# Optimization experiments

Hardware: AMD Instinct MI355X
Metric: run time of the kernel (lower is better)

The kernel has to match this reference:

```python
import math
import jax
import jax.numpy as jnp
from jax import lax

D_MODEL = 2048
BATCH = 8
SEQ = 2048
DEPTH = 2

GRID_W = 64
CTX_LEN = 256
HEAD_DIM = 128
N_MIXERS = 4
GROUP_HEADS = D_MODEL // HEAD_DIM // N_MIXERS
GROUP_WIDTH = GROUP_HEADS * HEAD_DIM
MIX_WIDTH = N_MIXERS * GROUP_WIDTH
GQA_HEADS = GROUP_HEADS
GQA_KV_HEADS = GROUP_HEADS // 2
NA_HEADS = GROUP_HEADS
WIN_ROWS = 8
WIN_COLS = 16
DIFF_HEADS = GROUP_HEADS
DIFF_QK_DIM = HEAD_DIM // 2
SWA_HEADS = GROUP_HEADS
SWA_KV_HEADS = GROUP_HEADS // 2
WINDOW = 128
Q_BLOCK = 128
MLP_HIDDEN = 4 * D_MODEL
N_MOD = 6
ROPE_THETA = 10000.0
NORM_EPS = 1e-6
NEG_INF = -1e30
PROJ_HEADS = (GQA_HEADS, GQA_KV_HEADS, GQA_KV_HEADS, NA_HEADS, NA_HEADS, NA_HEADS, 2 * DIFF_HEADS, 2 * DIFF_HEADS, DIFF_HEADS, SWA_HEADS, SWA_KV_HEADS, SWA_KV_HEADS)
PROJ_DIMS = (HEAD_DIM, HEAD_DIM, HEAD_DIM, HEAD_DIM, HEAD_DIM, HEAD_DIM, DIFF_QK_DIM, DIFF_QK_DIM, HEAD_DIM, HEAD_DIM, HEAD_DIM, HEAD_DIM)
PROJ_WIDTH = sum(h * d for h, d in zip(PROJ_HEADS, PROJ_DIMS))


def rms_norm(x, g):
    xf = x.astype(jnp.float32)
    y = xf * lax.rsqrt(jnp.mean(xf * xf, axis=-1, keepdims=True) + NORM_EPS)
    return (y * g.astype(jnp.float32)).astype(x.dtype)


def modulate(h, shift, scale):
    return h * (1 + scale) + shift


def axial_rope(n_tok, dim):
    t = jnp.arange(n_tok)
    row = (t // GRID_W).astype(jnp.float32)
    col = (t % GRID_W).astype(jnp.float32)
    n_freq = dim // 4
    inv_freq = ROPE_THETA ** (-jnp.arange(n_freq, dtype=jnp.float32) / n_freq)
    ang = jnp.concatenate([row[:, None] * inv_freq, col[:, None] * inv_freq], axis=-1)
    return jnp.cos(ang), jnp.sin(ang)


def apply_rope(x, cos, sin):
    xf = x.astype(jnp.float32).reshape(*x.shape[:-1], -1, 2)
    x0, x1 = xf[..., 0], xf[..., 1]
    c = cos[None, :, None, :]
    s = sin[None, :, None, :]
    return jnp.stack([x0 * c - x1 * s, x0 * s + x1 * c], axis=-1).reshape(x.shape).astype(x.dtype)


def split_heads(p):
    parts, start = [], 0
    for h, d in zip(PROJ_HEADS, PROJ_DIMS):
        parts.append(p[..., start:start + h * d].reshape(*p.shape[:-1], h, d))
        start += h * d
    return parts


def to_blocks(a, size):
    b, s = a.shape[:2]
    return jnp.swapaxes(a.reshape(b, s // size, size, *a.shape[2:]), 0, 1)


def from_blocks(a):
    nb, b, size = a.shape[:3]
    return jnp.swapaxes(a, 0, 1).reshape(b, nb * size, *a.shape[3:])


def gqa_attend(q, k, v, bias=None, sink=None):
    b, nq, h, d = q.shape
    hkv = k.shape[2]
    g = h // hkv
    qg = q.reshape(b, nq, hkv, g, d)
    s = jnp.einsum('bqhgd,bkhd->bhgqk', qg, k).astype(jnp.float32) * (d ** -0.5)
    if bias is not None:
        s = s + bias
    if sink is not None:
        sk = jnp.broadcast_to(sink.astype(jnp.float32).reshape(1, hkv, g, 1, 1), s.shape[:-1] + (1,))
        p = jax.nn.softmax(jnp.concatenate([s, sk], axis=-1), axis=-1)[..., :-1]
    else:
        p = jax.nn.softmax(s, axis=-1)
    o = jnp.einsum('bhgqk,bkhd->bqhgd', p.astype(v.dtype), v)
    return o.reshape(b, nq, h * v.shape[-1])


def mixer_global_gqa(q, k, v, qc, kc, vc, gq, gk, cos, sin, with_ctx):
    q = apply_rope(rms_norm(q, gq), cos, sin)
    k = apply_rope(rms_norm(k, gk), cos, sin)
    kc = rms_norm(kc, gk)
    k_all = jnp.concatenate([k, kc], axis=1)
    v_all = jnp.concatenate([v, vc], axis=1)
    out = from_blocks(lax.map(lambda qb: gqa_attend(qb, k_all, v_all), to_blocks(q, Q_BLOCK)))
    out_c = gqa_attend(rms_norm(qc, gq), kc, vc) if with_ctx else None
    return out, out_c


def mixer_neighbourhood(q, k, v, qc, kc, vc, rpb, with_ctx):
    b, s, h, d = q.shape
    rows = s // GRID_W
    wr = min(WIN_ROWS, rows)
    wc = min(WIN_COLS, GRID_W)
    n_nb = wr * wc
    scale = d ** -0.5
    k_grid = k.reshape(b, rows, GRID_W, h, d)
    v_grid = v.reshape(b, rows, GRID_W, h, d)
    col = jnp.arange(GRID_W)
    col_idx = jnp.clip(col - wc // 2, 0, GRID_W - wc)[:, None] + jnp.arange(wc)[None, :]
    dcol = col_idx - col[:, None] + WIN_COLS - 1

    def row_block(args):
        r, qr = args
        r_start = jnp.clip(r - wr // 2, 0, rows - wr)
        kr = lax.dynamic_slice_in_dim(k_grid, r_start, wr, axis=1)[:, :, col_idx]
        vr = lax.dynamic_slice_in_dim(v_grid, r_start, wr, axis=1)[:, :, col_idx]
        drow = r_start + jnp.arange(wr) - r + WIN_ROWS - 1
        bias = rpb[:, drow[None, :, None], dcol[:, None, :]].astype(jnp.float32)
        s_nb = jnp.einsum('bqhd,biqjhd->bhqij', qr, kr).astype(jnp.float32) * scale + bias[None]
        s_cx = jnp.einsum('bqhd,bkhd->bhqk', qr, kc).astype(jnp.float32) * scale
        p = jax.nn.softmax(jnp.concatenate([s_nb.reshape(b, h, GRID_W, n_nb), s_cx], axis=-1), axis=-1).astype(v.dtype)
        o = (jnp.einsum('bhqij,biqjhd->bqhd', p[..., :n_nb].reshape(b, h, GRID_W, wr, wc), vr)
             + jnp.einsum('bhqk,bkhd->bqhd', p[..., n_nb:], vc))
        return o.reshape(b, GRID_W, h * d)

    out = from_blocks(lax.map(row_block, (jnp.arange(rows), to_blocks(q, GRID_W))))
    out_c = gqa_attend(qc, kc, vc) if with_ctx else None
    return out, out_c


def diff_attend(q, k, v, lam):
    s = jnp.einsum('bqhd,bkhd->bhqk', q, k).astype(jnp.float32) * (q.shape[-1] ** -0.5)
    a = jax.nn.softmax(s, axis=-1)
    p = (a[:, 0::2] - lam * a[:, 1::2]).astype(v.dtype)
    return jnp.einsum('bhqk,bkhd->bqhd', p, v)


def mixer_diff(q, k, v, qc, kc, vc, lq1, lk1, lq2, lk2, gsub, lam_init, cos, sin, with_ctx):
    f32 = jnp.float32
    lam = (jnp.exp(jnp.sum(lq1.astype(f32) * lk1.astype(f32)))
           - jnp.exp(jnp.sum(lq2.astype(f32) * lk2.astype(f32))) + lam_init)
    q = apply_rope(q, cos, sin)
    k = apply_rope(k, cos, sin)
    k_all = jnp.concatenate([k, kc], axis=1)
    v_all = jnp.concatenate([v, vc], axis=1)

    def post(o):
        return (rms_norm(o, gsub) * (1 - lam_init)).reshape(o.shape[0], o.shape[1], -1)

    out = from_blocks(lax.map(lambda qb: post(diff_attend(qb, k_all, v_all, lam)), to_blocks(q, Q_BLOCK)))
    out_c = post(diff_attend(qc, kc, vc, lam)) if with_ctx else None
    return out, out_c


def mixer_window_gqa(q, k, v, qc, kc, vc, sink, cos, sin, with_ctx):
    b, s = q.shape[:2]
    span = Q_BLOCK + 2 * WINDOW
    q = apply_rope(q, cos, sin)
    k = apply_rope(k, cos, sin)
    pad = ((0, 0), (WINDOW, WINDOW), (0, 0), (0, 0))
    k_pad = jnp.pad(k, pad)
    v_pad = jnp.pad(v, pad)
    ctx_bias = jnp.zeros((Q_BLOCK, kc.shape[1]), jnp.float32)

    def block(args):
        i, qb = args
        start = i * Q_BLOCK
        kb = lax.dynamic_slice_in_dim(k_pad, start, span, axis=1)
        vb = lax.dynamic_slice_in_dim(v_pad, start, span, axis=1)
        q_pos = start + jnp.arange(Q_BLOCK)
        k_pos = start - WINDOW + jnp.arange(span)
        valid = (k_pos[None, :] >= 0) & (k_pos[None, :] < s) & (jnp.abs(q_pos[:, None] - k_pos[None, :]) <= WINDOW)
        bias = jnp.concatenate([jnp.where(valid, 0.0, NEG_INF), ctx_bias], axis=-1)
        return gqa_attend(qb, jnp.concatenate([kb, kc], axis=1), jnp.concatenate([vb, vc], axis=1), bias=bias, sink=sink)

    out = from_blocks(lax.map(block, (jnp.arange(s // Q_BLOCK), to_blocks(q, Q_BLOCK))))
    out_c = gqa_attend(qc, kc, vc, sink=sink) if with_ctx else None
    return out, out_c


def squared_relu_mlp(h, w_up, w_down):
    return jnp.square(jax.nn.relu(h @ w_up)) @ w_down


def setup_inputs(seed: int = 0) -> dict:
    key = jax.random.key(seed)
    ks = iter(jax.random.split(key, 24))

    def nrm(shape, scale=1.0):
        return jax.random.normal(next(ks), shape, jnp.float32) * scale

    def gain(shape):
        return 1.0 + 0.1 * nrm(shape)

    L = DEPTH
    return {
        'x': nrm((BATCH, SEQ, D_MODEL)),
        'c': nrm((BATCH, D_MODEL)),
        'ctx': nrm((BATCH, CTX_LEN, D_MODEL)),
        'c_ctx': nrm((D_MODEL,)),
        'g_mix': gain((L, D_MODEL)),
        'g_mlp': gain((L, D_MODEL)),
        'w_mod': nrm((L, D_MODEL, N_MOD * D_MODEL), 0.5 * D_MODEL ** -0.5),
        'b_mod': nrm((L, N_MOD * D_MODEL), 0.02),
        'w_in': nrm((L, D_MODEL, PROJ_WIDTH), D_MODEL ** -0.5),
        'w_out': nrm((L, MIX_WIDTH, D_MODEL), MIX_WIDTH ** -0.5),
        'gqa_gq': gain((L, HEAD_DIM)),
        'gqa_gk': gain((L, HEAD_DIM)),
        'na_rpb': nrm((L, NA_HEADS, 2 * WIN_ROWS - 1, 2 * WIN_COLS - 1), 0.1),
        'diff_lq1': nrm((L, DIFF_QK_DIM), 0.1),
        'diff_lk1': nrm((L, DIFF_QK_DIM), 0.1),
        'diff_lq2': nrm((L, DIFF_QK_DIM), 0.1),
        'diff_lk2': nrm((L, DIFF_QK_DIM), 0.1),
        'diff_gsub': gain((L, HEAD_DIM)),
        'swa_sink': nrm((L, SWA_HEADS), 0.5),
        'w_up': nrm((L, D_MODEL, MLP_HIDDEN), D_MODEL ** -0.5),
        'w_down': nrm((L, MLP_HIDDEN, D_MODEL), MLP_HIDDEN ** -0.5),
        'g_final': gain((D_MODEL,)),
    }


def reference(x, c, ctx, c_ctx, g_mix, g_mlp, w_mod, b_mod, w_in, w_out, gqa_gq, gqa_gk, na_rpb,
              diff_lq1, diff_lk1, diff_lq2, diff_lk2, diff_gsub, swa_sink, w_up, w_down, g_final):
    b, s, _ = x.shape
    cos_h, sin_h = axial_rope(s, HEAD_DIM)
    cos_d, sin_d = axial_rope(s, DIFF_QK_DIM)
    cond_x = jax.nn.silu(c)
    cond_c = jax.nn.silu(c_ctx)
    for l in range(DEPTH):
        with_ctx = l < DEPTH - 1
        mod_x = (cond_x @ w_mod[l] + b_mod[l]).reshape(b, N_MOD, 1, D_MODEL)
        mod_c = (cond_c @ w_mod[l] + b_mod[l]).reshape(N_MOD, 1, D_MODEL)
        hx = modulate(rms_norm(x, g_mix[l]), mod_x[:, 0], mod_x[:, 1])
        hc = modulate(rms_norm(ctx, g_mix[l]), mod_c[0], mod_c[1])
        (aq, ak, av, bq, bk, bv, cq, ck, cv, dq, dk, dv) = split_heads(hx @ w_in[l])
        (aqc, akc, avc, bqc, bkc, bvc, cqc, ckc, cvc, dqc, dkc, dvc) = split_heads(hc @ w_in[l])
        oa, oa_c = mixer_global_gqa(aq, ak, av, aqc, akc, avc, gqa_gq[l], gqa_gk[l], cos_h, sin_h, with_ctx)
        ob, ob_c = mixer_neighbourhood(bq, bk, bv, bqc, bkc, bvc, na_rpb[l], with_ctx)
        oc, oc_c = mixer_diff(cq, ck, cv, cqc, ckc, cvc, diff_lq1[l], diff_lk1[l], diff_lq2[l], diff_lk2[l],
                              diff_gsub[l], 0.8 - 0.6 * math.exp(-0.3 * l), cos_d, sin_d, with_ctx)
        od, od_c = mixer_window_gqa(dq, dk, dv, dqc, dkc, dvc, swa_sink[l], cos_h, sin_h, with_ctx)
        x = x + mod_x[:, 2] * (jnp.concatenate([oa, ob, oc, od], axis=-1) @ w_out[l])
        x = x + mod_x[:, 5] * squared_relu_mlp(modulate(rms_norm(x, g_mlp[l]), mod_x[:, 3], mod_x[:, 4]), w_up[l], w_down[l])
        if with_ctx:
            ctx = ctx + mod_c[2] * (jnp.concatenate([oa_c, ob_c, oc_c, od_c], axis=-1) @ w_out[l])
            ctx = ctx + mod_c[5] * squared_relu_mlp(modulate(rms_norm(ctx, g_mlp[l]), mod_c[3], mod_c[4]), w_up[l], w_down[l])
    return rms_norm(x, g_final)
```

## Files before the change

kernel.hip:

```cpp
#include <hip/hip_runtime.h>
#include <hip/hip_cooperative_groups.h>
#include <cstdio>
#include <cstdint>
namespace cg = cooperative_groups;

constexpr int DM = 2048, NB = 8, SEQ = 2048, CTXL = 256, PW = 5120, HID = 8192, HIDP = HID + 64  , NMOD = 6, MODW = NMOD * DM;
constexpr int MX = NB * SEQ, MC = NB * CTXL, MT = MX + MC;
constexpr float NORM_EPS = 1e-6f;
constexpr int NWAVES = 8, NTHREADS = 512;
constexpr int LDS_BYTES = 147456;
constexpr size_t WIN_B = (size_t)PW * DM * 2, WOUT_B = (size_t)DM * DM * 2, WUP_B = (size_t)HID * DM * 2, WDN_B = (size_t)DM * HIDP * 2, WL_B = WIN_B + WOUT_B + WUP_B + WDN_B;
constexpr size_t WS_WT = 1u << 20;
constexpr size_t WS_MOD = WS_WT + 2 * WL_B;
constexpr size_t MOD_B = (size_t)2 * 9 * MODW * 4;
constexpr size_t WS_ROPE = WS_MOD + MOD_B;
constexpr size_t ROPE_B = (size_t)2048 * 64 * 4 * 2 + (size_t)2048 * 32 * 4 * 2;
constexpr size_t WS_X = WS_ROPE + ROPE_B;
constexpr size_t X_B = (size_t)MT * DM * 4;
constexpr size_t WS_H0 = WS_X + X_B;
constexpr size_t H0_B = (size_t)MT * DM * 2;
constexpr size_t WS_BIG = WS_H0 + H0_B;
constexpr size_t BIG_B = (size_t)MT * HIDP * 2;
constexpr size_t WS_P = WS_BIG, P_B = (size_t)MT * PW * 2;
constexpr size_t WS_AO = WS_P + P_B, AO_B = (size_t)MT * DM * 2;
// ... 489 lines not shown
}
__device__ __forceinline__ int v_st(int k, int c) { const int kk = (k & ~0xC) | ((k & 4) << 1) | ((k & 8) >> 1); return ((kk >> 3) * 4 + (c >> 5)) * 512 + ((kk & 7) * 32 + (c & 31)) * 2; }
__device__ __forceinline__ int v_rd_base(int lane) { return ((lane & 3) << 3) | (((lane >> 2) & 3) << 6) | (((lane >> 4) & 1) << 5) | (((lane >> 5) & 1) << 8); }
constexpr int v_rd_off(int d0, int ks, int half) { return d0 * 512 + ks * 4096 + half * 2048; }
template <int OFF> __device__ __forceinline__ s16x4 tr_read(int vb) {
  s16x4 r; asm volatile("ds_read_b64_tr_b16 %0, %1 offset:%2" : "=&v"(r) : "v"(vb), "i"(OFF) : "memory"); return r;
}
template <int D0> __device__ __forceinline__ void pv_one(f32x16& od, int vb, bf16x8 pa0, bf16x8 pa1, bf16x8 pa2, bf16x8 pa3) {
  const s16x4 l0 = tr_read<v_rd_off(D0, 0, 0)>(vb), h0 = tr_read<v_rd_off(D0, 0, 1)>(vb), l1 = tr_read<v_rd_off(D0, 1, 0)>(vb), h1 = tr_read<v_rd_off(D0, 1, 1)>(vb);
  const s16x4 l2 = tr_read<v_rd_off(D0, 2, 0)>(vb), h2 = tr_read<v_rd_off(D0, 2, 1)>(vb), l3 = tr_read<v_rd_off(D0, 3, 0)>(vb), h3 = tr_read<v_rd_off(D0, 3, 1)>(vb);
  asm volatile("s_waitcnt lgkmcnt(0)" ::: "memory"); SBAR();
#define PK(L, H) (bf16x8){L[0], L[1], L[2], L[3], H[0], H[1], H[2], H[3]}
  od = __builtin_amdgcn_mfma_f32_32x32x16_bf16(pa0, PK(l0, h0), od, 0, 0, 0);
  od = __builtin_amdgcn_mfma_f32_32x32x16_bf16(pa1, PK(l1, h1), od, 0, 0, 0);
  od = __builtin_amdgcn_mfma_f32_32x32x16_bf16(pa2, PK(l2, h2), od, 0, 0, 0);
  od = __builtin_amdgcn_mfma_f32_32x32x16_bf16(pa3, PK(l3, h3), od, 0, 0, 0);
#undef PK
}
__device__ __forceinline__ void pv_d0(f32x16* o, int vb, bf16x8 pa0, bf16x8 pa1, bf16x8 pa2, bf16x8 pa3) {
  pv_one<0>(o[0], vb, pa0, pa1, pa2, pa3); pv_one<1>(o[1], vb, pa0, pa1, pa2, pa3); pv_one<2>(o[2], vb, pa0, pa1, pa2, pa3); pv_one<3>(o[3], vb, pa0, pa1, pa2, pa3);
}
struct AttnUnit {
  const bf16* Q; const bf16* K; const bf16* V; bf16* O;
  int ctx_row0, lat_row0, nctx, nt;
  int qpos0, kpos0;
  float C, thr_raw;
  int nsub, sub;
  float lam, post;
  const float* gsub;
  float sink; int has_sink;
  const float* rpb;
  float* stash;
};
#ifndef B_PIPE
#define B_PIPE 0
#endif
#ifndef ATT_SDEPTH
#define ATT_SDEPTH 1
#endif
#ifndef ATT_SDEPTH_FULL
#define ATT_SDEPTH_FULL 1
#endif
#ifndef ATT_SDEPTH_HALF
#define ATT_SDEPTH_HALF 2
#endif
constexpr int LDK = 128, LDO = 2048;
constexpr int SHM_V = 16384, SHM_K = 16384;
constexpr int ATT_WS_OFF = 2 * SHM_V + 2 * SHM_K, ATT_RPB_OFF = ATT_WS_OFF + NW_ * 64 * 4, ATT_LDS = ATT_RPB_OFF + 2048;

template <int MODE>
__device__ __forceinline__ void mask_tile(f32x16& p0, f32x16& p1, int j, const AttnUnit& u, int wid, int r32, int hi, const float* rpbL) {
  if (MODE == 0) return;
  if (j < u.nctx) return;
  int qi = u.qpos0 + wid * 32 + r32; asm volatile("" : "+v"(qi));
  if (MODE == 2) {
    const int kb = u.kpos0 + (j - u.nctx) * 64 + 4 * hi - qi;
#pragma unroll
    for (int r = 0; r < 16; ++r) { const int d0 = kb + (r & 3) + 8 * (r >> 2), d1 = d0 + 32;
      p0[r] = (d0 <= 128 && d0 >= -128) ? p0[r] : -1e30f; p1[r] = (d1 <= 128 && d1 >= -128) ? p1[r] : -1e30f; }
  } else {
    const int i = (u.kpos0 >> 6) + (j - u.nctx);
    const int qr_ = qi >> 6, qc = qi & 63;
    int rs = qr_ - 4; rs = rs < 0 ? 0 : (rs > 24 ? 24 : rs);
    int cs = qc - 8; cs = cs < 0 ? 0 : (cs > 48 ? 48 : cs);
    const bool rowok = (i >= rs) && (i < rs + 8);
    const int bbase = (i - qr_ + 7) * 31 + 15 - qc;
#pragma unroll
    for (int r = 0; r < 16; ++r) { const int c0 = (r & 3) + 8 * (r >> 2) + 4 * hi, c1 = c0 + 32;
        const bool ok0 = rowok && (unsigned)(c0 - cs) < 16u, ok1 = rowok && (unsigned)(c1 - cs) < 16u;
        const float b0 = rpbL[ok0 ? bbase + c0 : 0], b1 = rpbL[ok1 ? bbase + c1 : 0];
        p0[r] = ok0 ? p0[r] + b0 : -1e30f; p1[r] = ok1 ? p1[r] + b1 : -1e30f;
        if (r & 1) __builtin_amdgcn_sched_barrier(0); }
  }
}

#ifdef USE_SGB
#define SGB_QK() do { _Pragma("unroll") for (int i_ = 0; i_ < (FULL ? 16 : 8); ++i_) { __builtin_amdgcn_sched_group_barrier(0x008, 1, 0); __builtin_amdgcn_sched_group_barrier(0x100, 1, 0); __builtin_amdgcn_sched_group_barrier(0x002, SGB_NV, 0); } } while (0)
#else
#define SGB_QK() do { } while (0)
#endif
#ifndef SGB_NV
#define SGB_NV 6
#endif
template <int MODE, bool FULL>
__device__ __forceinline__ void attn_unit(const AttnUnit& u, char* lds) {
  using St = Stage<bf16>;
  constexpr int SDEPTH = (MODE == 0) ? (FULL ? ATT_SDEPTH_FULL : ATT_SDEPTH_HALF) : ATT_SDEPTH;
  int tid = threadIdx.x; asm volatile("" : "+v"(tid));
  const int wid = tid >> 6, lane = tid & 63, r32 = lane & 31, hi = lane >> 5;
  bf16* V_lds = (bf16*)lds; bf16* K_lds = (bf16*)(lds + 2 * SHM_V);
  float* ws = (float*)(lds + ATT_WS_OFF) + wid * 64; float* li_l = ws; float* al_l = ws + 32;
  float* rpbL = (float*)(lds + ATT_RPB_OFF);
#ifdef T3
  const float C = 0.1275174f, thr_raw = 90.5f;
#else
  const float C = u.C, thr_raw = u.thr_raw;
#endif
  __syncthreads();
  if (MODE == 1) { if (tid < 465) rpbL[tid] = u.rpb[tid] * 11.313708498984761f; }
  const int sr = tid >> 4, sc = (tid & 15) * 8, vst0 = v_st(sr, sc), vst1 = v_st(32 + sr, sc);
  const int vb0 = (int)(uintptr_t)V_lds + v_rd_base(lane);
  const unsigned kvoff = (unsigned)(sr * LDK + sc);
  const int NT = u.nt;
#define TROW(j) ((j) < u.nctx ? u.ctx_row0 + (j) * 64 : u.lat_row0 + ((j) - u.nctx) * 64)
  const int sub = u.sub; {
  float m_reg = -1e29f, l_reg = 0; f32x16 o[4] = {}; bf16x8 qr[8];
  const bf16* Qw = u.Q + (long)(wid * QBLK + r32) * LDK + hi * 8;
  constexpr bool qfull = FULL; const int koff = qfull ? 0 : sub * 128, qoff = qfull ? 0 : sub * 64;
#pragma unroll
  for (int d0 = 0; d0 < 8; ++d0) qr[d0] = St::ld8(Qw + (d0 < 4 ? qoff : 0) + d0 * 16);
  struct { typename St::T vs0, vs1, ks0, ks1; } sr_[SDEPTH];
#define SLOAD(i, tj) do { const long ro_ = (long)TROW(tj) * LDK; const bf16* kb_ = u.K + ro_; const bf16* vb_ = u.V + ro_; sr_[i].vs0 = St::ld8(vb_ + kvoff); sr_[i].vs1 = St::ld8(vb_ + 32 * LDK + kvoff); \
    sr_[i].ks0 = St::ld8(kb_ + kvoff); sr_[i].ks1 = St::ld8(kb_ + 32 * LDK + kvoff); } while (0)
#define SWRITE(b, i) do { *(bf16x8*)((char*)V_lds + (b) * SHM_V + vst0) = St::tobf(sr_[i].vs0);          \
    *(bf16x8*)((char*)V_lds + (b) * SHM_V + vst1) = St::tobf(sr_[i].vs1); int kc = sc * 2;               \
    *(bf16x8*)((char*)K_lds + (b) * SHM_K + KSWZ(sr, kc)) = St::tobf(sr_[i].ks0);                       \
    *(bf16x8*)((char*)K_lds + (b) * SHM_K + KSWZ(32 + sr, kc)) = St::tobf(sr_[i].ks1); } while (0)
#define SWAIT() do { if (SDEPTH == 2) asm volatile("s_waitcnt vmcnt(4)" ::: "memory"); else asm volatile("s_waitcnt vmcnt(0)" ::: "memory"); } while (0)
#define RESC(a) do { if (__any((a) < 1.f)) { if (hi == 0) al_l[r32] = (a); asm volatile("s_waitcnt lgkmcnt(0)" ::: "memory"); \
    for (int d = 0; d < 4; ++d) for (int r = 0; r < 16; ++r) o[d][r] *= al_l[crow(r, hi)]; } } while (0)
  f32x16 pA0, pA1, pB0, pB1; float mnA, mnB, alA, alB; bf16x8 pa0, pa1, pa2, pa3;
  constexpr int SE = 0, SO = SDEPTH - 1;
  if constexpr (MODE == 1 && !B_PIPE) {
  __syncthreads();
  SLOAD(SE, 0); asm volatile("s_waitcnt vmcnt(0)" ::: "memory"); SWRITE(0, SE); __syncthreads();
  for (int j = 0; j < NT; ++j) {
    const int bsel = j & 1;
    if (j + 1 < NT) SLOAD(SE, j + 1);
    SBAR(); qkt<FULL>(pA0, pA1, (bf16*)((char*)K_lds + bsel * SHM_K), qr, r32, hi, koff);
    mask_tile<MODE>(pA0, pA1, j, u, wid, r32, hi, rpbL); partialSM(pA0, pA1, m_reg, mnA, alA, C, thr_raw);
    RESC(alA);
    finishSM(pA0, pA1, alA, l_reg, pa0, pa1, pa2, pa3); SBAR();
    pv_d0(o, vb0 + bsel * (int)SHM_V, pa0, pa1, pa2, pa3);
    if (j + 1 < NT) { asm volatile("s_waitcnt vmcnt(0)" ::: "memory"); if (bsel) SWRITE(0, SE); else SWRITE(1, SE); }
    __syncthreads();
  }
  } else {
  __syncthreads();
  SLOAD(SE, 0); asm volatile("s_waitcnt vmcnt(0)" ::: "memory"); SWRITE(0, SE);
  if (SDEPTH == 1) SLOAD(SO, 1);
  __syncthreads();
  qkt<FULL>(pA0, pA1, K_lds, qr, r32, hi, koff); mask_tile<MODE>(pA0, pA1, 0, u, wid, r32, hi, rpbL); partialSM(pA0, pA1, m_reg, mnA, alA, C, thr_raw);
  if (SDEPTH == 2) { SLOAD(SO, 1); if (2 < NT) SLOAD(SE, 2); }
  SWAIT(); SWRITE(1, SO); __syncthreads();
  for (int j = 1; j + 1 < NT; j += 2) {
#ifdef EARLY_LOAD
    SLOAD(SO, j + SDEPTH); SBAR();
#endif
    SBAR(); qkt<FULL>(pB0, pB1, (bf16*)((char*)K_lds + SHM_K), qr, r32, hi, koff);
    finishSM(pA0, pA1, alA, l_reg, pa0, pa1, pa2, pa3); SGB_QK(); SBAR();
#ifndef EARLY_LOAD
    SLOAD(SO, j + SDEPTH); SBAR();
#endif
    pv_d0(o, vb0, pa0, pa1, pa2, pa3); mask_tile<MODE>(pB0, pB1, j, u, wid, r32, hi, rpbL); partialSM(pB0, pB1, m_reg, mnB, alB, C, thr_raw);
    __syncthreads(); SWAIT(); SWRITE(0, SE);
    RESC(alB); __syncthreads();
#ifdef EARLY_LOAD
    if (SDEPTH == 1 || j + 3 < NT) SLOAD(SE, j + 1 + SDEPTH); SBAR();
#endif
    SBAR(); qkt<FULL>(pA0, pA1, K_lds, qr, r32, hi, koff);
    finishSM(pB0, pB1, alB, l_reg, pa0, pa1, pa2, pa3); SGB_QK(); SBAR();
#ifndef EARLY_LOAD
    if (SDEPTH == 1 || j + 3 < NT) SLOAD(SE, j + 1 + SDEPTH); SBAR();
#endif
    pv_d0(o, vb0 + (int)SHM_V, pa0, pa1, pa2, pa3); mask_tile<MODE>(pA0, pA1, j + 1, u, wid, r32, hi, rpbL); partialSM(pA0, pA1, m_reg, mnA, alA, C, thr_raw);
    __syncthreads(); SWAIT(); SWRITE(1, SO);
    RESC(alA); __syncthreads();
  }
  SBAR(); qkt<FULL>(pB0, pB1, (bf16*)((char*)K_lds + SHM_K), qr, r32, hi, koff);
  finishSM(pA0, pA1, alA, l_reg, pa0, pa1, pa2, pa3); SBAR();
  pv_d0(o, vb0, pa0, pa1, pa2, pa3); mask_tile<MODE>(pB0, pB1, NT - 1, u, wid, r32, hi, rpbL); partialSM(pB0, pB1, m_reg, mnB, alB, C, thr_raw);
  __syncthreads(); RESC(alB);
  finishSM(pB0, pB1, alB, l_reg, pa0, pa1, pa2, pa3); SBAR();
  pv_d0(o, vb0 + (int)SHM_V, pa0, pa1, pa2, pa3);
  }
  asm volatile("s_waitcnt vmcnt(0)" ::: "memory");
  if (u.has_sink) l_reg += __builtin_amdgcn_exp2f(u.sink * 1.4426950408889634f - m_reg * C);
  if (hi == 0) li_l[r32] = l_reg; asm volatile("s_waitcnt lgkmcnt(0)" ::: "memory");
  float rli[16];
#pragma unroll
  for (int r = 0; r < 16; ++r) rli[r] = __builtin_amdgcn_rcpf(li_l[crow(r, hi)]);
#pragma unroll
  for (int r = 0; r < 16; ++r)
#pragma unroll
    for (int d0 = 0; d0 < 4; ++d0) o[d0][r] *= rli[r];
  if (u.nsub == 2) {
    float* sp = u.stash + (long)u.sub * (256 * 128) + (long)(wid * QBLK) * 128 + r32;
#pragma unroll
    for (int r = 0; r < 16; ++r)
#pragma unroll
      for (int d0 = 0; d0 < 4; ++d0) sp[crow(r, hi) * 128 + d0 * 32] = o[d0][r];
  } else {
    bf16* Ow = u.O + (long)(wid * QBLK) * LDO + r32;
#pragma unroll
    for (int r = 0; r < 16; ++r)
#pragma unroll
      for (int d0 = 0; d0 < 4; ++d0) Ow[(long)crow(r, hi) * LDO + d0 * 32] = (bf16)f2bf(o[d0][r]);
  }
  }
#undef TROW
#undef SLOAD
#undef SWRITE
#undef SWAIT
#undef RESC
}

__device__ __forceinline__ void unit_finish(const AttnUnit& u) {
  int tid = threadIdx.x; asm volatile("" : "+v"(tid));
  const int wid = tid >> 6, lane = tid & 63;
  if (u.nsub != 2 || u.sub == 0) return;
  __syncthreads();
  const float* s0 = u.stash + (long)(wid * QBLK) * 128 + 2 * lane; const float* s1 = s0 + 256 * 128;
  unsigned* op = (unsigned*)(u.O + (long)(wid * QBLK) * LDO) + lane;
  if (u.nsub == 2) {
    const float g0 = u.gsub[2 * lane] * u.post, g1 = u.gsub[2 * lane + 1] * u.post;
#pragma unroll 4
    for (int r = 0; r < 32; ++r) {
      const float a0 = s0[r * 128], a1 = s0[r * 128 + 1], b0 = s1[r * 128], b1 = s1[r * 128 + 1];
      const float v0 = a0 - u.lam * b0, v1 = a1 - u.lam * b1;
      float ss = v0 * v0 + v1 * v1;
      ss = ::wave_sum(ss);
      const float rn = 1.0f / sqrtf(ss * (1.0f / 128.0f) + 1e-6f);
      op[(long)r * (LDO / 2)] = pk2(v0 * rn * g0, v1 * rn * g1);
    }
  } else {
#pragma unroll 8
    for (int r = 0; r < 32; ++r) op[(long)r * (LDO / 2)] = pk2(s0[r * 128], s0[r * 128 + 1]);
  }
}
#undef SBAR
#undef KSWZ
}
struct Args { const float* in[22]; float* out; unsigned char* ws; int ph_lo, ph_hi; };
enum { I_X = 0, I_C, I_CTX, I_CCTX, I_GMIX, I_GMLP, I_WMOD, I_BMOD, I_WIN, I_WOUT, I_GQ, I_GK, I_RPB, I_LQ1, I_LK1, I_LQ2, I_LK2, I_GSUB, I_SINK, I_WUP, I_WDN, I_GFIN };
typedef float f32x4g __attribute__((ext_vector_type(4)));
typedef unsigned v4u __attribute__((ext_vector_type(4)));

__device__ __forceinline__ void transpose_item(const float* W, int K, int N, bf16* WT, int ldt, LAS float* scr, int item, int lane) {
    const int nblk = N / 32, kb = item / nblk, nb = item % nblk, k0 = 64 * kb, n0 = 32 * nb;
#pragma unroll 8
    for (int i = 0; i < 32; ++i) { const int kk = 2 * i + (lane >> 5); scr[kk * 33 + (lane & 31)] = W[(size_t)(k0 + kk) * N + n0 + (lane & 31)]; }
    asm volatile("s_waitcnt lgkmcnt(0)" ::: "memory");
    const int c = lane & 7;
#pragma unroll
    for (int j = 0; j < 4; ++j) { const int n = (lane >> 3) + 8 * j; const LAS float* s = scr + (8 * c) * 33 + n;
        v4u o; o.x = pk2(s[0 * 33], s[1 * 33]); o.y = pk2(s[2 * 33], s[3 * 33]); o.z = pk2(s[4 * 33], s[5 * 33]); o.w = pk2(s[6 * 33], s[7 * 33]);
        *(v4u*)(WT + (size_t)(n0 + n) * ldt + k0 + 8 * c) = o; }
    asm volatile("s_waitcnt lgkmcnt(0)" ::: "memory");
}

__device__ __forceinline__ void weight_transposes(const Args& a, unsigned char* lds_, int l, int wg, int nwg_) {
    int tid_ = threadIdx.x; asm volatile("" : "+v"(tid_)); const int lane = tid_ & 63, wave = tid_ >> 6; const int gw = wg * NWAVES + wave, NGW = nwg_ * NWAVES;
    LAS float* scr = (LAS float*)((LAS unsigned char*)lds_ + wave * 16384);
    constexpr int I_IN = (DM / 64) * (PW / 32), I_OUT = (DM / 64) * (DM / 32), I_UP = (DM / 64) * (HID / 32), I_DN = (HID / 64) * (DM / 32), I_L = I_IN + I_OUT + I_UP + I_DN;
    bf16* wt = (bf16*)(a.ws + WS_WT + (size_t)l * WL_B);
    for (int it = gw; it < I_L; it += NGW) {
        int r = it;
        if (r < I_IN) { transpose_item(a.in[I_WIN] + (size_t)l * DM * PW, DM, PW, wt, DM, scr, r, lane); continue; } r -= I_IN;
        if (r < I_OUT) { transpose_item(a.in[I_WOUT] + (size_t)l * DM * DM, DM, DM, (bf16*)((unsigned char*)wt + WIN_B), DM, scr, r, lane); continue; } r -= I_OUT;
        if (r < I_UP) { transpose_item(a.in[I_WUP] + (size_t)l * DM * HID, DM, HID, (bf16*)((unsigned char*)wt + WIN_B + WOUT_B), DM, scr, r, lane); continue; } r -= I_UP;
        transpose_item(a.in[I_WDN] + (size_t)l * HID * DM, HID, DM, (bf16*)((unsigned char*)wt + WIN_B + WOUT_B + WUP_B), HIDP, scr, r, lane);
    }
}

__device__ __forceinline__ void phase_prologue(const Args& a, unsigned char* lds_, int G, int vcu) {
    int tid_ = threadIdx.x; asm volatile("" : "+v"(tid_)); const int tid = tid_, lane = tid & 63, wave = tid >> 6;
    float* cond = (float*)lds_;
    float* part = (float*)(lds_ + 9 * 2048 * 4);
    __syncthreads();
    for (int i = tid; i < 9 * 2048; i += NTHREADS) { const int r = i >> 11, k = i & 2047; const float v = r < 8 ? a.in[I_C][r * 2048 + k] : a.in[I_CCTX][k]; cond[i] = v / (1.0f + expf(-v)); }
    __syncthreads();
    float* MOD = (float*)(a.ws + WS_MOD);
    for (int item = blockIdx.x; item < 768; item += G) {
        const int l = item / 384, n0 = (item % 384) * 32;
        const float* W = a.in[I_WMOD] + (size_t)l * 2048 * MODW + n0;
        const int kq = tid >> 3, c4 = tid & 7;
        float acc[9][4];
#pragma unroll
        for (int r = 0; r < 9; ++r)
#pragma unroll
            for (int j = 0; j < 4; ++j) acc[r][j] = 0.f;
#pragma unroll 2
        for (int i0 = 0; i0 < 32; i0 += 4) {
            f32x4g w[4];
#pragma unroll
            for (int i = 0; i < 4; ++i) w[i] = *(const f32x4g*)(W + (size_t)(kq * 32 + i0 + i) * MODW + c4 * 4);
#pragma unroll
            for (int r = 0; r < 9; ++r) { const f32x4g cv = *(const f32x4g*)(cond + r * 2048 + kq * 32 + i0);
#pragma unroll
                for (int i = 0; i < 4; ++i)
#pragma unroll
                    for (int j = 0; j < 4; ++j) acc[r][j] += cv[i] * w[i][j]; }
        }
#pragma unroll
        for (int r = 0; r < 9; ++r)
#pragma unroll
            for (int j = 0; j < 4; ++j) { float v = acc[r][j]; v = sum_xor<8>(v); v = sum_xor<16>(v); v = sum_xor<32>(v); if (lane < 8) part[(wave * 9 + r) * 32 + c4 * 4 + j] = v; }
        __syncthreads();
        if (tid < 288) { const int r = tid >> 5, n = tid & 31; float s = 0.f;
#pragma unroll
            for (int w = 0; w < 8; ++w) s += part[(w * 9 + r) * 32 + n];
            MOD[(size_t)(l * 9 + r) * MODW + n0 + n] = s + a.in[I_BMOD][l * MODW + n0 + n]; }
        __syncthreads();
    }
    weight_transposes(a, lds_, 0, vcu, G); weight_transposes(a, lds_, 1, vcu, G);
    float* cosH = (float*)(a.ws + WS_ROPE); float* sinH = cosH + 2048 * 64; float* cosD = sinH + 2048 * 64; float* sinD = cosD + 2048 * 32;
    for (int i = blockIdx.x * NTHREADS + tid; i < 2048 * 96; i += G * NTHREADS) {
        if (i < 2048 * 64) { const int t = i >> 6, p = i & 63; const float pos = (float)(p < 32 ? (t >> 6) : (t & 63)); const float f = powf(10000.0f, -(float)(p & 31) / 32.0f); const float ang = pos * f; cosH[i] = cosf(ang); sinH[i] = sinf(ang); }
        else { const int k = i - 2048 * 64, t = k >> 5, p = k & 31; const float pos = (float)(p < 16 ? (t >> 6) : (t & 63)); const float f = powf(10000.0f, -(float)(p & 15) / 16.0f); const float ang = pos * f; cosD[k] = cosf(ang); sinD[k] = sinf(ang); }
    }
}

// ... 33 lines not shown
            s += (v[j].x * v[j].x + v[j].y * v[j].y) + (v[j].z * v[j].z + v[j].w * v[j].w); }
        const float rstd = 1.0f / sqrtf(wave_sum(s) * (1.0f / DM) + NORM_EPS);
        const f32x4g* gp = (const f32x4g*)g + lane; f32x4g* op = (f32x4g*)(out + (size_t)m * DM) + lane;
#pragma unroll
        for (int j = 0; j < 8; ++j) op[64 * j] = (v[j] * rstd) * gp[64 * j];
    }
}

__device__ __forceinline__ void phase_qkprep(bf16* P, const float* gq, const float* gk, const float* rope, int G, int vcu) {
    int tid_ = threadIdx.x; asm volatile("" : "+v"(tid_)); const int lane = tid_ & 63, wave = tid_ >> 6; const int gw = vcu * NWAVES + wave, NGW = G * NWAVES;
    const float* cosH = rope; const float* sinH = cosH + 2048 * 64; const float* cosD = sinH + 2048 * 64; const float* sinD = cosD + 2048 * 32;
    const float gq0 = gq[2 * lane], gq1 = gq[2 * lane + 1], gk0 = gk[2 * lane], gk1 = gk[2 * lane + 1];
    for (int m = gw; m < MT; m += NGW) {
        const bool lat = m < MX; const int pos = m & 2047;
        unsigned* row = (unsigned*)(P + (size_t)m * PW) + lane;
        float cH = 1.f, sH = 0.f, cD = 1.f, sD = 0.f;
        if (lat) { cH = cosH[pos * 64 + lane]; sH = sinH[pos * 64 + lane]; cD = cosD[pos * 32 + (lane & 31)]; sD = sinD[pos * 32 + (lane & 31)]; }
#pragma unroll
        for (int blk = 0; blk < 6; ++blk) {
            const unsigned w = row[blk * 64]; float x0 = bf2f(w & 0xffffu), x1 = bf2f(w >> 16);
            const float ss = wave_sum(x0 * x0 + x1 * x1); const float rn = 1.0f / sqrtf(ss * (1.0f / 128.0f) + NORM_EPS);
            x0 = x0 * rn * (blk < 4 ? gq0 : gk0); x1 = x1 * rn * (blk < 4 ? gq1 : gk1);
            const float y0 = x0 * cH - x1 * sH, y1 = x0 * sH + x1 * cH;
            row[blk * 64] = pk2(y0, y1);
        }
        if (lat) {
#pragma unroll
            for (int blk = 0; blk < 8; ++blk) {
                const unsigned w = row[(2560 / 2) + blk * 64]; const float x0 = bf2f(w & 0xffffu), x1 = bf2f(w >> 16);
                row[(2560 / 2) + blk * 64] = pk2(x0 * cD - x1 * sD, x0 * sD + x1 * cD);
            }
#pragma unroll
            for (int blk = 0; blk < 6; ++blk) {
                const unsigned w = row[(4096 / 2) + blk * 64]; const float x0 = bf2f(w & 0xffffu), x1 = bf2f(w >> 16);
                row[(4096 / 2) + blk * 64] = pk2(x0 * cH - x1 * sH, x0 * sH + x1 * cH);
            }
        }
    }
}

#ifndef AM1
#define AM1 1
#define AM2 2
#endif
__device__ __forceinline__ void phase_attention(const Args& a, int layer, unsigned char* lds_, int G, int vcu) {
    bf16* P = (bf16*)(a.ws + WS_P); bf16* AO = (bf16*)(a.ws + WS_AO);
    const float LOG2E = 1.4426950408889634f;
    const float lam_init = 0.8f - 0.6f * expf(-0.3f * (float)layer);
    float lam;
    { int lane = threadIdx.x & 63; asm volatile("" : "+v"(lane)); const float* q1 = a.in[I_LQ1] + layer * 64, *k1 = a.in[I_LK1] + layer * 64, *q2 = a.in[I_LQ2] + layer * 64, *k2 = a.in[I_LK2] + layer * 64;
      const float s1 = wave_sum(q1[lane] * k1[lane]), s2 = wave_sum(q2[lane] * k2[lane]); lam = expf(s1) - expf(s2) + lam_init; lam = __builtin_bit_cast(float, __builtin_amdgcn_readfirstlane(__builtin_bit_cast(int, lam))); }
    const int nround = layer == 0 ? 7 : 5;
    for (int vu = vcu; vu < 256; vu += G) {
    for (int round = 0; round < nround; ++round) {
        att::AttnUnit u; int type, b, h, qb; bool isctx = false; u.sub = 0;
        if (round < 5) { b = vu >> 5; h = (vu >> 3) & 3; qb = vu & 7;
            const int rr = (h < 2) ? round : (round + 2) % 5;
            type = rr < 2 ? 2 : (rr == 2 ? 0 : (rr == 3 ? 1 : 3)); u.sub = rr == 1 ? 1 : 0; }
        else { if (vu & 1) continue; const int idx = vu >> 1; b = idx >> 4; type = (idx >> 2) & 3; h = idx & 3; qb = 0; isctx = true; if (round == 6) { if (type != 2) continue; u.sub = 1; } }
        const int kvh = (type == 0 || type == 3) ? (h >> 1) : h;
        const int qcol = type == 0 ? h * 128 : type == 1 ? 1024 + h * 128 : type == 2 ? 2560 + h * 128 : 4096 + h * 128;
        const int kcol = type == 0 ? 512 + kvh * 128 : type == 1 ? 1536 + kvh * 128 : type == 2 ? 3072 + kvh * 128 : 4608 + kvh * 128;
        const int vcol = type == 0 ? 768 + kvh * 128 : type == 1 ? 2048 + kvh * 128 : type == 2 ? 3584 + kvh * 128 : 4864 + kvh * 128;
        const int ocol = type * 512 + h * 128;
        const int qrow0 = isctx ? MX + b * CTXL : b * SEQ + qb * 256;
        u.Q = P + ((size_t)(qcol >> 7) * MT + qrow0) * 128; u.K = P + (size_t)(kcol >> 7) * MT * 128; u.V = P + (size_t)(vcol >> 7) * MT * 128; u.O = AO + (size_t)qrow0 * DM + ocol;
        u.ctx_row0 = MX + b * CTXL; u.nctx = 4; u.qpos0 = qb * 256;
        int t_lo = 0, nlat = 32;
        if (isctx) nlat = 0;
        else if (type == 1) { const int r0 = qb * 4; int lo = r0 - 4; lo = lo < 0 ? 0 : (lo > 24 ? 24 : lo); int hi = r0 - 1; hi = hi < 0 ? 0 : (hi > 24 ? 24 : hi); hi += 8; if ((hi - lo) & 1) hi += 1; t_lo = lo; nlat = hi - lo; }
        else if (type == 3) { int lo = qb * 4 - 2; lo = lo < 0 ? 0 : lo; int hi = qb * 4 + 6; hi = hi > 32 ? 32 : hi; t_lo = lo; nlat = hi - lo; }
        u.lat_row0 = b * SEQ + t_lo * 64; u.kpos0 = t_lo * 64; u.nt = 4 + nlat;
        const float scale = type == 2 ? 0.125f : 0.088388347648318440f;
        u.C = scale * LOG2E; u.thr_raw = 8.0f / scale;
        u.nsub = type == 2 ? 2 : 1; u.lam = lam; u.post = 1.0f - lam_init; u.gsub = a.in[I_GSUB] + layer * 128;
        u.has_sink = type == 3; u.sink = type == 3 ? a.in[I_SINK][layer * 4 + h] : 0.f;
        u.rpb = a.in[I_RPB] + (size_t)(layer * 4 + h) * 465;
        u.stash = (float*)(a.ws + WS_STASH) + (size_t)blockIdx.x * 2 * 256 * 128;
#ifdef ATT_DUP_ROUND
        for (int dup_ = 0; dup_ < (round == ATT_DUP_ROUND ? 2 : 1); ++dup_) {
#else
        {
#endif
        if (!isctx && type == 1) att::attn_unit<AM1, true>(u, (char*)lds_);
        else if (!isctx && type == 3) att::attn_unit<AM2, true>(u, (char*)lds_);
        else if (type == 2) att::attn_unit<0, false>(u, (char*)lds_);
        else att::attn_unit<0, true>(u, (char*)lds_);
        att::unit_finish(u);
        }
    }
    }
}
#ifndef PHMASK
#define PHMASK 1023
#endif
#ifndef REP_ATT
#define REP_ATT 1
#endif
#ifndef REP_UP
#define REP_UP 1
#endif
#ifndef REP_IN
#define REP_IN 1
#endif
#ifndef REP_PRO
#define REP_PRO 1
#endif
#ifndef REP_SYNC
#define REP_SYNC 1
#endif
#ifndef REP_NORM
#define REP_NORM 1
#endif
#ifndef REP_INQK
#define REP_INQK 1
#endif
#ifndef REP_DN
#define REP_DN 1
#endif
#ifndef DN_WGM
#define DN_WGM 4
#endif
#ifndef USE_XB
#define USE_XB 0
#endif
#ifndef RES_SP2
#define RES_SP2 true
#endif
#ifndef DN_KCH
#define DN_KCH 1
#endif
#ifndef MK_COOP
#define MK_COOP 1
#endif
constexpr int N_PHASES = 18;
__global__ void __launch_bounds__(NTHREADS) fwd_kernel(Args a) {
    extern __shared__ __attribute__((aligned(16))) unsigned char lds[];
    cg::grid_group grid = cg::this_grid();
    const int G = gridDim.x, bx = blockIdx.x;
    const int vcu = (G % 8 == 0) ? (bx % 8) * (G / 8) + bx / 8 : bx;
#define IN(k) (a.ph_lo <= (k) && (k) < a.ph_hi)
#define SEAM(k) do { if (IN(k) && IN((k) + 1)) for (int rs_ = 0; rs_ < REP_SYNC; ++rs_) { if (a.ph_lo < 0) grid.sync(); else xcd_barrier(xbar); }     } while (0)
    unsigned char* ws = a.ws;
    volatile LAS unsigned* xst = (volatile LAS unsigned*)((LAS unsigned char*)lds + 131072 + 64);
    if (threadIdx.x < 2) xst[threadIdx.x] = 0u;
    __syncthreads();
    XcdBarrier xbar; xbar.bar = (unsigned*)ws; xbar.x = 0; xbar.st = nullptr;
    if (a.ph_hi - a.ph_lo > 1) xbar = xcd_barrier_post((unsigned*)ws, xst);
    #if PHMASK & 1
    if (IN(0)) for (int rep_ = 0; rep_ < REP_PRO; ++rep_) phase_prologue(a, lds, G, vcu);
#endif
    SEAM(0);
    for (int l = 0; l < 2; ++l) {
        const int pb = 1 + 8 * l;
        asm volatile("" : "+s"(ws));
        bf16* X = (bf16*)(ws + WS_X); bf16* H0 = (bf16*)(ws + WS_H0); bf16* P = (bf16*)(ws + WS_P); bf16* AO = (bf16*)(ws + WS_AO); bf16* HM = (bf16*)(ws + WS_BIG);
        const float* modl = (const float*)(ws + WS_MOD) + (size_t)l * 9 * MODW;
        const bf16* Win = (const bf16*)(ws + WS_WT + (size_t)l * WL_B); const bf16* Wout = (const bf16*)((const unsigned char*)Win + WIN_B);
        const bf16* Wup = (const bf16*)((const unsigned char*)Wout + WOUT_B); const bf16* Wdn = (const bf16*)((const unsigned char*)Wup + WUP_B);
        const int M2 = l == 0 ? MT : MX;
#if PHMASK & 2
        if (IN(pb + 0)) for (int rep_ = 0; rep_ < REP_NORM; ++rep_) phase_norm(l == 0 ? (const void*)a.in[I_X] : (const void*)X, l == 1, l == 0 ? (const void*)a.in[I_CTX] : (const void*)(X + (size_t)MX * DM), l == 1, MT, a.in[I_GMIX] + l * DM, modl, 0, 1, H0, l == 1 ? (const float*)(ws + WS_STASH) : nullptr, (const float*)(ws + WS_MOD) + 8 * MODW + 5 * DM, nullptr, G, vcu);
#endif
        SEAM(pb + 0);
        for (int rq_ = 0; rq_ < REP_INQK; ++rq_) {
#if PHMASK & 4
        if (IN(pb + 1)) for (int rep_ = 0; rep_ < REP_IN; ++rep_) { pg8::Gemm g{H0, Win, MT, PW, DM, DM}; pg8::StaticOrder S; S.init(MT, PW, G, bx); pg8::EpiInProj E{P, MT, a.in[I_GQ] + l * 128, a.in[I_GK] + l * 128, (const float*)(ws + WS_ROPE), (LAS float*)((LAS unsigned char*)lds + 131072 + 1024)};
            pg8::gemm_phase<pg8::EpiInProj, pg8::StaticOrder, true, true>((LAS unsigned char*)lds, g, S, E); }
#endif
        SEAM(pb + 1);
        }
#if PHMASK & 16
        if (IN(pb + 3)) for (int rep_ = 0; rep_ < REP_ATT; ++rep_) phase_attention(a, l, lds, G, vcu);
#endif
        SEAM(pb + 3);
#if PHMASK & 32
        if (IN(pb + 4)) {
            { pg8::Gemm g{AO, Wout, MX, DM, DM, DM}; pg8::ChunkOrder S; S.init(MX, DM, G, bx, 8, 1);
              if (l == 0) { pg8::EpiResidB<true> E{a.in[I_X], nullptr, X, modl + 2 * DM}; pg8::gemm_phase<pg8::EpiResidB<true>, pg8::ChunkOrder, true, RES_SP2>((LAS unsigned char*)lds, g, S, E); }
              else { pg8::EpiResidB<false> E{nullptr, X, X, modl + 2 * DM}; pg8::gemm_phase<pg8::EpiResidB<false>, pg8::ChunkOrder, true, RES_SP2>((LAS unsigned char*)lds, g, S, E); } }
            if (l == 0) {
              pg8::Gemm g{AO, Wout, MT, DM, DM, DM / 4}; pg8::SplitOrder S; S.init(MX / 256, MC / 256, DM / 256, 4, G, bx); pg8::EpiPart E{(float*)(ws + WS_STASH), MX / 256, (size_t)MC * DM};
              pg8::gemm_phase<pg8::EpiPart, pg8::SplitOrder, true, true>((LAS unsigned char*)lds, g, S, E); }
        }
#endif
        SEAM(pb + 4);
#if PHMASK & 64
        if (IN(pb + 5)) for (int rep_ = 0; rep_ < REP_NORM; ++rep_) phase_norm(X, true, l == 0 ? (const void*)a.in[I_CTX] : (const void*)(X + (size_t)MX * DM), l == 1, M2, a.in[I_GMLP] + l * DM, modl, 3, 4, H0, l == 0 ? (const float*)(ws + WS_STASH) : nullptr, (const float*)(ws + WS_MOD) + 8 * MODW + 2 * DM, l == 0 ? X + (size_t)MX * DM : nullptr, G, vcu);
#endif
        SEAM(pb + 5);
#if PHMASK & 128
        if (IN(pb + 6)) for (int rep_ = 0; rep_ < REP_UP; ++rep_) { pg8::Gemm g{H0, Wup, M2, HID, DM, DM}; pg8::StaticOrder S; S.init(M2, HID, G, bx); pg8::EpiStore<1> E{HM, HIDP};
            pg8::gemm_phase<pg8::EpiStore<1>, pg8::StaticOrder, true, true>((LAS unsigned char*)lds, g, S, E); }
#endif
        SEAM(pb + 6);
#if PHMASK & 256
        if (IN(pb + 7)) {
            { const int nch = (((MX / 256) * (DM / 256)) % G == 0) ? DN_KCH : 1;
              pg8::Gemm g{HM, Wdn, MX, DM, HIDP, HID / nch}; pg8::ChunkOrder S; S.init(MX, DM, G, bx, DN_WGM, nch); pg8::EpiResidB<false> E{nullptr, X, X, modl + 5 * DM};
              pg8::gemm_phase<pg8::EpiResidB<false>, pg8::ChunkOrder, true, RES_SP2>((LAS unsigned char*)lds, g, S, E); }
            if (l == 0) {
              pg8::Gemm g{HM, Wdn, MT, DM, HIDP, HID / 4}; pg8::SplitOrder S; S.init(MX / 256, MC / 256, DM / 256, 4, G, bx); pg8::EpiPart E{(float*)(ws + WS_STASH), MX / 256, (size_t)MC * DM};
              pg8::gemm_phase<pg8::EpiPart, pg8::SplitOrder, true, true>((LAS unsigned char*)lds, g, S, E); }
        }
#endif
        SEAM(pb + 7);
    }
#if PHMASK & 512
    if (IN(17)) phase_final((const bf16*)(ws + WS_X), a.in[I_GFIN], a.out, G, vcu);
#endif
#undef IN
#undef SEAM
}

extern "C" void kernel_launch(void* const* d_in, const int* in_sizes, int n_in, void* d_out, int out_size, void* d_ws, size_t ws_size, hipStream_t stream) {
    static int grid = 0;
    if (grid == 0) {
        if (n_in != 22 || out_size != MX * DM || ws_size < WS_END) { fprintf(stderr, "kernel_launch: unexpected shapes (n_in %d out %d ws %zu need %zu)\n", n_in, out_size, ws_size, (size_t)WS_END); grid = -1; return; }
        int dev = 0, cus = 0, per_cu = 0;
        hipGetDevice(&dev); hipDeviceGetAttribute(&cus, hipDeviceAttributeMultiprocessorCount, dev);
        if (hipFuncSetAttribute((const void*)fwd_kernel, hipFuncAttributeMaxDynamicSharedMemorySize, LDS_BYTES) != hipSuccess) { fprintf(stderr, "kernel_launch: hipFuncSetAttribute failed\n"); grid = -1; return; }
        if (hipOccupancyMaxActiveBlocksPerMultiprocessor(&per_cu, (const void*)fwd_kernel, NTHREADS, LDS_BYTES) != hipSuccess || per_cu < 1) { fprintf(stderr, "kernel_launch: occupancy query gave %d\n", per_cu); per_cu = 1; }
        (void)hipGetLastError();
        grid = cus * per_cu;
        fprintf(stderr, "kernel_launch: grid %d (cus %d x %d)\n", grid, cus, per_cu);
    }
    if (grid < 0) return;
    (void)hipMemsetAsync(d_ws, 0, 16384, stream);
    Args a{};
    for (int i = 0; i < 22; ++i) a.in[i] = (const float*)d_in[i];
    a.out = (float*)d_out; a.ws = (unsigned char*)d_ws;
#if MK_COOP
    a.ph_lo = 0; a.ph_hi = N_PHASES;
    void* args[] = {&a};
    hipError_t e = hipLaunchCooperativeKernel((const void*)fwd_kernel, dim3(grid), dim3(NTHREADS), args, LDS_BYTES, stream);
    if (e != hipSuccess) fprintf(stderr, "kernel_launch: cooperative launch failed: %s (grid %d)\n", hipGetErrorString(e), grid);
#else
    for (int ph = 0; ph < N_PHASES; ++ph) { a.ph_lo = ph; a.ph_hi = ph + 1; hipLaunchKernelGGL(fwd_kernel, dim3(grid), dim3(NTHREADS), LDS_BYTES, stream, a); }
#endif
}
```

Before: 4.020 ms.

## Stage attention output through LDS as bf16 and add staggered softmax schedule

Result: no change. 4.022 ms, median of 2 (+0.1%).

```diff
diff --git a/kernel.hip b/kernel.hip
--- a/kernel.hip
+++ b/kernel.hip
@@ -595,7 +595,7 @@
 #ifndef SGB_NV
 #define SGB_NV 6
 #endif
-template <int MODE, bool FULL>
+template <int MODE, bool FULL, bool LATE>
 __device__ __forceinline__ void attn_unit(const AttnUnit& u, char* lds) {
   using St = Stage<bf16>;
   constexpr int SDEPTH = (MODE == 0) ? (FULL ? ATT_SDEPTH_FULL : ATT_SDEPTH_HALF) : ATT_SDEPTH;
@@ -656,27 +656,29 @@
   qkt<FULL>(pA0, pA1, K_lds, qr, r32, hi, koff); mask_tile<MODE>(pA0, pA1, 0, u, wid, r32, hi, rpbL); partialSM(pA0, pA1, m_reg, mnA, alA, C, thr_raw);
   if (SDEPTH == 2) { SLOAD(SO, 1); if (2 < NT) SLOAD(SE, 2); }
   SWAIT(); SWRITE(1, SO); __syncthreads();
+#ifdef ATT_PURE
+#define PURE_SBAR() SBAR()
+#else
+#define PURE_SBAR() do { } while (0)
+#endif
+#define STEP_EARLY(pc0, pc1, mnc, alc, pp0, pp1, alp, KB, VB, tj, LOADSTMT) do { \
+    SBAR(); qkt<FULL>(pc0, pc1, KB, qr, r32, hi, koff); PURE_SBAR(); finishSM(pp0, pp1, alp, l_reg, pa0, pa1, pa2, pa3); SBAR(); \
+    LOADSTMT; SBAR(); \
+    pv_d0(o, VB, pa0, pa1, pa2, pa3); PURE_SBAR(); mask_tile<MODE>(pc0, pc1, tj, u, wid, r32, hi, rpbL); partialSM(pc0, pc1, m_reg, mnc, alc, C, thr_raw); } while (0)
+#define STEP_LATE(pc0, pc1, mnc, alc, pp0, pp1, alp, KB, VB, tj, LOADSTMT) do { \
+    SBAR(); finishSM(pp0, pp1, alp, l_reg, pa0, pa1, pa2, pa3); SBAR(); \
+    qkt<FULL>(pc0, pc1, KB, qr, r32, hi, koff); SBAR(); \
+    LOADSTMT; SBAR(); \
+    mask_tile<MODE>(pc0, pc1, tj, u, wid, r32, hi, rpbL); partialSM(pc0, pc1, m_reg, mnc, alc, C, thr_raw); SBAR(); \
+    pv_d0(o, VB, pa0, pa1, pa2, pa3); } while (0)
+  constexpr bool late = LATE;
   for (int j = 1; j + 1 < NT; j += 2) {
-#ifdef EARLY_LOAD
-    SLOAD(SO, j + SDEPTH); SBAR();
-#endif
-    SBAR(); qkt<FULL>(pB0, pB1, (bf16*)((char*)K_lds + SHM_K), qr, r32, hi, koff);
-    finishSM(pA0, pA1, alA, l_reg, pa0, pa1, pa2, pa3); SGB_QK(); SBAR();
-#ifndef EARLY_LOAD
-    SLOAD(SO, j + SDEPTH); SBAR();
-#endif
-    pv_d0(o, vb0, pa0, pa1, pa2, pa3); mask_tile<MODE>(pB0, pB1, j, u, wid, r32, hi, rpbL); partialSM(pB0, pB1, m_reg, mnB, alB, C, thr_raw);
+    if constexpr (late) STEP_LATE(pB0, pB1, mnB, alB, pA0, pA1, alA, (bf16*)((char*)K_lds + SHM_K), vb0, j, SLOAD(SO, j + SDEPTH));
+    else STEP_EARLY(pB0, pB1, mnB, alB, pA0, pA1, alA, (bf16*)((char*)K_lds + SHM_K), vb0, j, SLOAD(SO, j + SDEPTH));
     __syncthreads(); SWAIT(); SWRITE(0, SE);
     RESC(alB); __syncthreads();
-#ifdef EARLY_LOAD
-    if (SDEPTH == 1 || j + 3 < NT) SLOAD(SE, j + 1 + SDEPTH); SBAR();
-#endif
-    SBAR(); qkt<FULL>(pA0, pA1, K_lds, qr, r32, hi, koff);
-    finishSM(pB0, pB1, alB, l_reg, pa0, pa1, pa2, pa3); SGB_QK(); SBAR();
-#ifndef EARLY_LOAD
-    if (SDEPTH == 1 || j + 3 < NT) SLOAD(SE, j + 1 + SDEPTH); SBAR();
-#endif
-    pv_d0(o, vb0 + (int)SHM_V, pa0, pa1, pa2, pa3); mask_tile<MODE>(pA0, pA1, j + 1, u, wid, r32, hi, rpbL); partialSM(pA0, pA1, m_reg, mnA, alA, C, thr_raw);
+    if constexpr (late) STEP_LATE(pA0, pA1, mnA, alA, pB0, pB1, alB, K_lds, vb0 + (int)SHM_V, j + 1, if (SDEPTH == 1 || j + 3 < NT) SLOAD(SE, j + 1 + SDEPTH));
+    else STEP_EARLY(pA0, pA1, mnA, alA, pB0, pB1, alB, K_lds, vb0 + (int)SHM_V, j + 1, if (SDEPTH == 1 || j + 3 < NT) SLOAD(SE, j + 1 + SDEPTH));
     __syncthreads(); SWAIT(); SWRITE(1, SO);
     RESC(alA); __syncthreads();
   }
@@ -697,12 +699,13 @@
   for (int r = 0; r < 16; ++r)
 #pragma unroll
     for (int d0 = 0; d0 < 4; ++d0) o[d0][r] *= rli[r];
+#ifdef O_DIRECT
   if (u.nsub == 2) {
-    float* sp = u.stash + (long)u.sub * (256 * 128) + (long)(wid * QBLK) * 128 + r32;
+    bf16* sp = (bf16*)u.stash + (long)u.sub * (256 * 128) + (long)(wid * QBLK) * 128 + r32;
 #pragma unroll
     for (int r = 0; r < 16; ++r)
 #pragma unroll
-      for (int d0 = 0; d0 < 4; ++d0) sp[crow(r, hi) * 128 + d0 * 32] = o[d0][r];
+      for (int d0 = 0; d0 < 4; ++d0) sp[crow(r, hi) * 128 + d0 * 32] = (bf16)f2bf(o[d0][r]);
   } else {
     bf16* Ow = u.O + (long)(wid * QBLK) * LDO + r32;
 #pragma unroll
@@ -710,8 +713,27 @@
 #pragma unroll
       for (int d0 = 0; d0 < 4; ++d0) Ow[(long)crow(r, hi) * LDO + d0 * 32] = (bf16)f2bf(o[d0][r]);
   }
+#else
+  __syncthreads();
+  { __attribute__((address_space(3))) char* so = (__attribute__((address_space(3))) char*)lds + wid * 8192;
+#pragma unroll
+    for (int r = 0; r < 16; ++r)
+#pragma unroll
+      for (int d0 = 0; d0 < 4; ++d0) *(__attribute__((address_space(3))) bf16*)(so + crow(r, hi) * 256 + (d0 * 32 + r32) * 2) = (bf16)(cvtpk(o[d0][r], o[d0][r]) & 0xffffu);
+    asm volatile("s_waitcnt lgkmcnt(0)" ::: "memory");
+    const bool dm = (u.nsub == 2);
+    bf16* dst = dm ? (bf16*)u.stash + (long)u.sub * (256 * 128) + (long)(wid * QBLK) * 128 : u.O + (long)(wid * QBLK) * LDO;
+    const long pitch = dm ? 128 : LDO;
+#pragma unroll
+    for (int it = 0; it < 8; ++it) { const int ch = it * 64 + lane, row = ch >> 4, cc = ch & 15;
+      const u32x4 w = *(const __attribute__((address_space(3))) u32x4*)(so + row * 256 + cc * 16);
+      *(u32x4*)(dst + (long)row * pitch + cc * 8) = w; }
+  }
+#endif
   }
 #undef TROW
+#undef STEP_EARLY
+#undef STEP_LATE
 #undef SLOAD
 #undef SWRITE
 #undef SWAIT
@@ -723,24 +745,23 @@
   const int wid = tid >> 6, lane = tid & 63;
   if (u.nsub != 2 || u.sub == 0) return;
   __syncthreads();
-  const float* s0 = u.stash + (long)(wid * QBLK) * 128 + 2 * lane; const float* s1 = s0 + 256 * 128;
+  const unsigned* s0 = (const unsigned*)((const bf16*)u.stash + (long)(wid * QBLK) * 128) + lane; const unsigned* s1 = s0 + 256 * 128 / 2;
   unsigned* op = (unsigned*)(u.O + (long)(wid * QBLK) * LDO) + lane;
-  if (u.nsub == 2) {
+  {
     const float g0 = u.gsub[2 * lane] * u.post, g1 = u.gsub[2 * lane + 1] * u.post;
-#pragma unroll 4
+#pragma unroll 8
     for (int r = 0; r < 32; ++r) {
-      const float a0 = s0[r * 128], a1 = s0[r * 128 + 1], b0 = s1[r * 128], b1 = s1[r * 128 + 1];
+      const unsigned wa = s0[r * 64], wb = s1[r * 64];
+      const float a0 = bf2f(wa & 0xffffu), a1 = bf2f(wa >> 16), b0 = bf2f(wb & 0xffffu), b1 = bf2f(wb >> 16);
       const float v0 = a0 - u.lam * b0, v1 = a1 - u.lam * b1;
       float ss = v0 * v0 + v1 * v1;
       ss = ::wave_sum(ss);
       const float rn = 1.0f / sqrtf(ss * (1.0f / 128.0f) + 1e-6f);
       op[(long)r * (LDO / 2)] = pk2(v0 * rn * g0, v1 * rn * g1);
     }
-  } else {
-#pragma unroll 8
-    for (int r = 0; r < 32; ++r) op[(long)r * (LDO / 2)] = pk2(s0[r * 128], s0[r * 128 + 1]);
   }
 }
+
 #undef SBAR
 #undef KSWZ
 }
@@ -940,10 +961,15 @@
 #else
         {
 #endif
-        if (!isctx && type == 1) att::attn_unit<AM1, true>(u, (char*)lds_);
-        else if (!isctx && type == 3) att::attn_unit<AM2, true>(u, (char*)lds_);
-        else if (type == 2) att::attn_unit<0, false>(u, (char*)lds_);
-        else att::attn_unit<0, true>(u, (char*)lds_);
+#ifdef ATT_STAGGER
+        const bool late = __builtin_amdgcn_readfirstlane((int)(threadIdx.x >> 6)) >= 4;
+#else
+        const bool late = false;
+#endif
+        if (!isctx && type == 1) att::attn_unit<AM1, true, false>(u, (char*)lds_);
+        else if (!isctx && type == 3) { if (late) att::attn_unit<AM2, true, true>(u, (char*)lds_); else att::attn_unit<AM2, true, false>(u, (char*)lds_); }
+        else if (type == 2) { if (late) att::attn_unit<0, false, true>(u, (char*)lds_); else att::attn_unit<0, false, false>(u, (char*)lds_); }
+        else { if (late) att::attn_unit<0, true, true>(u, (char*)lds_); else att::attn_unit<0, true, false>(u, (char*)lds_); }
         att::unit_finish(u);
         }
     }
@@ -987,6 +1013,9 @@
 #endif
 #ifndef DN_KCH
 #define DN_KCH 1
+#endif
+#ifndef UP_ALIGN
+#define UP_ALIGN true
 #endif
 #ifndef MK_COOP
 #define MK_COOP 1
@@ -1011,7 +1040,6 @@
     SEAM(0);
     for (int l = 0; l < 2; ++l) {
         const int pb = 1 + 8 * l;
-        asm volatile("" : "+s"(ws));
         bf16* X = (bf16*)(ws + WS_X); bf16* H0 = (bf16*)(ws + WS_H0); bf16* P = (bf16*)(ws + WS_P); bf16* AO = (bf16*)(ws + WS_AO); bf16* HM = (bf16*)(ws + WS_BIG);
         const float* modl = (const float*)(ws + WS_MOD) + (size_t)l * 9 * MODW;
         const bf16* Win = (const bf16*)(ws + WS_WT + (size_t)l * WL_B); const bf16* Wout = (const bf16*)((const unsigned char*)Win + WIN_B);
@@ -1049,7 +1077,7 @@
         SEAM(pb + 5);
 #if PHMASK & 128
         if (IN(pb + 6)) for (int rep_ = 0; rep_ < REP_UP; ++rep_) { pg8::Gemm g{H0, Wup, M2, HID, DM, DM}; pg8::StaticOrder S; S.init(M2, HID, G, bx); pg8::EpiStore<1> E{HM, HIDP};
-            pg8::gemm_phase<pg8::EpiStore<1>, pg8::StaticOrder, true, true>((LAS unsigned char*)lds, g, S, E); }
+            pg8::gemm_phase<pg8::EpiStore<1>, pg8::StaticOrder, UP_ALIGN, true>((LAS unsigned char*)lds, g, S, E); }
 #endif
         SEAM(pb + 6);
 #if PHMASK & 256
```
